# Optimization experiments

Hardware: AMD Instinct MI355X
Metric: run time of the kernel (lower is better)

The kernel has to match this reference:

```python
"""One post-norm DeepNorm hybrid decoder layer (DEPTH=1).

Residual stream h (BATCH, SEQ, D_MODEL) is the normalised input of every mixer.
Token-mixing sub-layer (parallel branches, Griffin-style gated merge):
  proj = h @ w_in -> [pool channels | SSD z | SSD xBC | SSD dt | 2 gate logits]
  branch A: causal multi-scale average pooling minus identity (windows 2/4/8/16
            on four channel groups, cumulative-sum form), per-group linear map,
            per-channel scale                                  -> D_MODEL wide
  branch B: Mamba-2 SSD (depthwise causal conv on x/B/C, grouped B/C, chunked
            scan, SiLU-gated RMSNorm), projected 2*D_MODEL -> D_MODEL
  merged = sigmoid(g_A) * y_A + sigmoid(g_B) * y_B ; mix = merged @ w_out
  h <- LayerNorm(alpha * h + mix)
Channel mixer: h <- LayerNorm(alpha * h + relu(h @ w_up)^2 @ w_down)
Input x: (BATCH, SEQ, D_MODEL) float32.  Output: (BATCH, SEQ, D_MODEL).
"""
import jax, jax.numpy as jnp
from jax import lax
import numpy as np

D_MODEL = 1024
BATCH = 32
SEQ = 2048
DEPTH = 1

POOL_WIDTH = D_MODEL
POOL_WINDOWS = (2, 4, 8, 16)
POOL_GROUPS = len(POOL_WINDOWS)
POOL_GROUP_WIDTH = POOL_WIDTH // POOL_GROUPS
SSD_EXPAND = 2
SSD_INNER = SSD_EXPAND * D_MODEL
SSD_HEAD_DIM = 64
SSD_HEADS = SSD_INNER // SSD_HEAD_DIM
SSD_GROUPS = 8
SSD_HEADS_PER_GROUP = SSD_HEADS // SSD_GROUPS
SSD_STATE = 128
SSD_CONV = 4
SSD_CHUNK = 256
SSD_CONV_DIM = SSD_INNER + 2 * SSD_GROUPS * SSD_STATE
SSD_NORM_GROUP = SSD_INNER // SSD_GROUPS
D_FF = 4 * D_MODEL
N_BRANCHES = 2
OFF_POOL = POOL_WIDTH
OFF_Z = OFF_POOL + SSD_INNER
OFF_XBC = OFF_Z + SSD_CONV_DIM
OFF_DT = OFF_XBC + SSD_HEADS
IN_PROJ_WIDTH = OFF_DT + N_BRANCHES * D_MODEL
DEEPNORM_ALPHA = (2.0 * DEPTH) ** 0.25
DEEPNORM_BETA = (8.0 * DEPTH) ** -0.25
LN_EPS = 1e-5
RMS_EPS = 1e-5


def layer_norm(x, g, b):
    xf = x.astype(jnp.float32)
    mu = jnp.mean(xf, axis=-1, keepdims=True)
    var = jnp.mean(jnp.square(xf - mu), axis=-1, keepdims=True)
    return ((xf - mu) * lax.rsqrt(var + LN_EPS) * g + b).astype(x.dtype)


def causal_multiscale_pool(u):
    """u (B,S,POOL_WIDTH) -> trailing-window mean minus token, (B,S,G,Cg) f32."""
    bsz, s, _ = u.shape
    uf = u.astype(jnp.float32).reshape(bsz, s, POOL_GROUPS, POOL_GROUP_WIDTH)
    cs = jnp.cumsum(uf, axis=1)
    pos = jnp.arange(1, s + 1, dtype=jnp.float32)
    outs = []
    for gi, w in enumerate(POOL_WINDOWS):
        csg = cs[:, :, gi]
        lag = jnp.pad(csg, ((0, 0), (w, 0), (0, 0)))[:, :s]
        cnt = jnp.minimum(pos, float(w))[None, :, None]
        outs.append((csg - lag) / cnt)
    pooled = jnp.stack(outs, axis=2)
    return pooled - uf


def causal_depthwise_conv(u, w, b):
    """u (B,S,C), w (K,C), b (C,): y_t = sum_k w_k * u_{t-K+1+k} + b."""
    k_width = w.shape[0]
    s = u.shape[1]
    up = jnp.pad(u, ((0, 0), (k_width - 1, 0), (0, 0)))
    y = up[:, 0:s] * w[0]
    for k in range(1, k_width):
        y = y + up[:, k:k + s] * w[k]
    return y + b


def segsum_exp(a):
    """a (..., T) -> L (..., T, T), L[i,j] = exp(sum_{j<k<=i} a_k) for i>=j else 0."""
    t = a.shape[-1]
    cs = jnp.cumsum(a, axis=-1)
    seg = cs[..., :, None] - cs[..., None, :]
    mask = jnp.tril(jnp.ones((t, t), dtype=bool))
    return jnp.exp(jnp.where(mask, seg, -jnp.inf))


def ssd_chunked(xdt, da, bm, cm):
    """Mamba-2 SSD over chunks.
    xdt (B,S,G,R,P) = x*dt ; da (B,S,G,R) = A*dt ; bm, cm (B,S,G,N).
    Returns y (B,S,G,R,P) with h_t = exp(da_t) h_{t-1} + B_t xdt_t^T, y_t = h_t C_t.
    """
    bsz, s = xdt.shape[:2]
    n_chunks = -(-s // SSD_CHUNK)
    pad = n_chunks * SSD_CHUNK - s

    def to_chunks(t):
        t = jnp.pad(t, ((0, 0), (0, pad)) + ((0, 0),) * (t.ndim - 2))
        return t.reshape((bsz, n_chunks, SSD_CHUNK) + t.shape[2:])

    xc, ac, bc, cc = to_chunks(xdt), to_chunks(da), to_chunks(bm), to_chunks(cm)
    a_cs = jnp.cumsum(ac, axis=2)
    lmat = segsum_exp(jnp.moveaxis(ac, 2, -1))
    cb = jnp.einsum('bclgn,bcsgn->bcgls', cc, bc)
    y_diag = jnp.einsum('bcgls,bcgrls,bcsgrp->bclgrp', cb, lmat, xc)
    decay_to_end = jnp.exp(a_cs[:, :, -1:] - a_cs)
    states = jnp.einsum('bclgn,bclgr,bclgrp->bcgrpn', bc, decay_to_end, xc)
    chunk_decay = jnp.exp(a_cs[:, :, -1])

    def step(h, inp):
        s_c, d_c = inp
        return d_c[..., None, None] * h + s_c, h

    h0 = jnp.zeros_like(states[:, 0])
    _, prev = lax.scan(step, h0, (jnp.moveaxis(states, 1, 0), jnp.moveaxis(chunk_decay, 1, 0)))
    prev = jnp.moveaxis(prev, 0, 1)
    y_off = jnp.einsum('bclgn,bcgrpn,bclgr->bclgrp', cc, prev, jnp.exp(a_cs))
    y = (y_diag + y_off).reshape((bsz, n_chunks * SSD_CHUNK) + xdt.shape[2:])
    return y[:, :s]


def hybrid_layer(h, w_in, b_gates, conv_w, conv_b, dt_bias, a_log, d_skip,
                 ssd_norm_w, w_ssd_proj, w_pool_group, pool_scale, w_out,
                 ln1_g, ln1_b, w_up, w_down, ln2_g, ln2_b):
    bsz, s, _ = h.shape
    proj = h @ w_in
    u_pool, z, xbc, dt_raw, gate_logits = jnp.split(
        proj, [OFF_POOL, OFF_Z, OFF_XBC, OFF_DT], axis=-1)
    gates = jax.nn.sigmoid((gate_logits + b_gates).astype(jnp.float32))
    gates = gates.reshape(bsz, s, N_BRANCHES, D_MODEL)

    pooled = causal_multiscale_pool(u_pool)
    y_pool = jnp.einsum('bsgc,gcd->bsgd', pooled, w_pool_group)
    y_pool = y_pool.reshape(bsz, s, POOL_WIDTH) * pool_scale

    xbc = jax.nn.silu(causal_depthwise_conv(xbc, conv_w, conv_b))
    xs, bm, cm = jnp.split(xbc, [SSD_INNER, SSD_INNER + SSD_GROUPS * SSD_STATE], axis=-1)
    xs = xs.astype(jnp.float32).reshape(bsz, s, SSD_GROUPS, SSD_HEADS_PER_GROUP, SSD_HEAD_DIM)
    bm = bm.astype(jnp.float32).reshape(bsz, s, SSD_GROUPS, SSD_STATE)
    cm = cm.astype(jnp.float32).reshape(bsz, s, SSD_GROUPS, SSD_STATE)
    dt = jax.nn.softplus(dt_raw.astype(jnp.float32) + dt_bias)
    dt = dt.reshape(bsz, s, SSD_GROUPS, SSD_HEADS_PER_GROUP)
    a = -jnp.exp(a_log.astype(jnp.float32)).reshape(SSD_GROUPS, SSD_HEADS_PER_GROUP)
    d = d_skip.astype(jnp.float32).reshape(SSD_GROUPS, SSD_HEADS_PER_GROUP)
    y = ssd_chunked(xs * dt[..., None], dt * a, bm, cm) + d[..., None] * xs
    y = y.reshape(bsz, s, SSD_INNER)
    yg = (y * jax.nn.silu(z.astype(jnp.float32))).reshape(bsz, s, SSD_GROUPS, SSD_NORM_GROUP)
    yg = yg * lax.rsqrt(jnp.mean(jnp.square(yg), axis=-1, keepdims=True) + RMS_EPS)
    yg = yg.reshape(bsz, s, SSD_INNER) * ssd_norm_w
    y_ssd = yg.astype(h.dtype) @ w_ssd_proj

    merged = gates[:, :, 0] * y_pool + gates[:, :, 1] * y_ssd
    mix = merged.astype(h.dtype) @ w_out
    h = layer_norm(DEEPNORM_ALPHA * h + mix, ln1_g, ln1_b)

    ff = jnp.square(jax.nn.relu(h @ w_up)) @ w_down
    h = layer_norm(DEEPNORM_ALPHA * h + ff, ln2_g, ln2_b)
    return h


def setup_inputs(seed: int = 0) -> dict:
    key = jax.random.key(seed)
    ks = jax.random.split(key, 20)
    nrm = lambda k, shape: jax.random.normal(k, shape, dtype=jnp.float32)
    x = nrm(ks[0], (BATCH, SEQ, D_MODEL))
    w_in = nrm(ks[1], (DEPTH, D_MODEL, IN_PROJ_WIDTH)) * D_MODEL ** -0.5
    b_gates = 0.1 * nrm(ks[2], (DEPTH, N_BRANCHES * D_MODEL))
    conv_w = nrm(ks[3], (DEPTH, SSD_CONV, SSD_CONV_DIM)) * SSD_CONV ** -0.5
    conv_b = 0.02 * nrm(ks[4], (DEPTH, SSD_CONV_DIM))
    dt0 = jnp.exp(jax.random.uniform(ks[5], (DEPTH, SSD_HEADS), dtype=jnp.float32,
                                     minval=np.log(1e-3), maxval=np.log(1e-1)))
    dt_bias = dt0 + jnp.log(-jnp.expm1(-dt0))
    a_log = jnp.log(jax.random.uniform(ks[6], (DEPTH, SSD_HEADS), dtype=jnp.float32,
                                       minval=1.0, maxval=16.0))
    d_skip = 1.0 + 0.1 * nrm(ks[7], (DEPTH, SSD_HEADS))
    ssd_norm_w = 1.0 + 0.02 * nrm(ks[8], (DEPTH, SSD_INNER))
    w_ssd_proj = nrm(ks[9], (DEPTH, SSD_INNER, D_MODEL)) * SSD_INNER ** -0.5
    w_pool_group = nrm(ks[10], (DEPTH, POOL_GROUPS, POOL_GROUP_WIDTH, POOL_GROUP_WIDTH)) * POOL_GROUP_WIDTH ** -0.5
    pool_scale = 1.0 + 0.02 * nrm(ks[11], (DEPTH, POOL_WIDTH))
    w_out = nrm(ks[12], (DEPTH, D_MODEL, D_MODEL)) * (D_MODEL ** -0.5 * DEEPNORM_BETA)
    ln1_g = 1.0 + 0.02 * nrm(ks[13], (DEPTH, D_MODEL))
    ln1_b = 0.02 * nrm(ks[14], (DEPTH, D_MODEL))
    w_up = nrm(ks[15], (DEPTH, D_MODEL, D_FF)) * D_MODEL ** -0.5
    w_down = nrm(ks[16], (DEPTH, D_FF, D_MODEL)) * (D_FF ** -0.5 * DEEPNORM_BETA)
    ln2_g = 1.0 + 0.02 * nrm(ks[17], (DEPTH, D_MODEL))
    ln2_b = 0.02 * nrm(ks[18], (DEPTH, D_MODEL))
    return {"x": x, "w_in": w_in, "b_gates": b_gates, "conv_w": conv_w, "conv_b": conv_b,
            "dt_bias": dt_bias, "a_log": a_log, "d_skip": d_skip, "ssd_norm_w": ssd_norm_w,
            "w_ssd_proj": w_ssd_proj, "w_pool_group": w_pool_group, "pool_scale": pool_scale,
            "w_out": w_out, "ln1_g": ln1_g, "ln1_b": ln1_b, "w_up": w_up, "w_down": w_down,
            "ln2_g": ln2_g, "ln2_b": ln2_b}


def reference(x, w_in, b_gates, conv_w, conv_b, dt_bias, a_log, d_skip, ssd_norm_w,
              w_ssd_proj, w_pool_group, pool_scale, w_out, ln1_g, ln1_b, w_up, w_down,
              ln2_g, ln2_b):
    h = x
    for layer in range(DEPTH):
        h = hybrid_layer(h, w_in[layer], b_gates[layer], conv_w[layer], conv_b[layer],
                         dt_bias[layer], a_log[layer], d_skip[layer], ssd_norm_w[layer],
                         w_ssd_proj[layer], w_pool_group[layer], pool_scale[layer],
                         w_out[layer], ln1_g[layer], ln1_b[layer], w_up[layer],
                         w_down[layer], ln2_g[layer], ln2_b[layer])
    return h
```

## Files before the change

kernel.hip:

```cpp
#include <hip/hip_runtime.h>
#include <hip/hip_cooperative_groups.h>
#include <cstdio>
namespace cg = cooperative_groups;

#define LAS __attribute__((address_space(3)))
typedef unsigned short bf16_t;
typedef short bf16x8 __attribute__((ext_vector_type(8)));
typedef float f32x4 __attribute__((ext_vector_type(4)));
typedef float f32x2 __attribute__((ext_vector_type(2)));
typedef unsigned u32x4 __attribute__((ext_vector_type(4)));
typedef unsigned u32x2 __attribute__((ext_vector_type(2)));

constexpr int T_TOK = 65536, SEQ = 2048, DM = 1024, DFF = 4096;
constexpr int N1 = 6400;
constexpr int N2 = 3072;
constexpr float ALPHA = 1.189207115002721f;
constexpr float LN_EPS = 1e-5f, RMS_EPS = 1e-5f;
constexpr size_t MiB = 1024ull * 1024ull;
constexpr size_t WS_RA = 0;
constexpr size_t WS_RB = 512 * MiB;
constexpr size_t WS_RC = 768 * MiB;
constexpr size_t WS_DT = 896 * MiB;
constexpr size_t WS_W  = 904 * MiB;
constexpr size_t WS_WIN1 = WS_W;
// ... 10 lines not shown
struct Params { const float* in[19]; float* out; unsigned char* ws; int ph_lo, ph_hi; };

__device__ __forceinline__ unsigned cvt_pk_bf16(float lo, float hi) { unsigned r; asm volatile("v_cvt_pk_bf16_f32 %0, %1, %2" : "=v"(r) : "v"(lo), "v"(hi)); return r; }
__device__ __forceinline__ float bf_lo(unsigned u) { return __uint_as_float(u << 16); }
__device__ __forceinline__ float bf_hi(unsigned u) { return __uint_as_float(u & 0xffff0000u); }
__device__ __forceinline__ float bf2f(bf16_t b) { return __uint_as_float(((unsigned)b) << 16); }
__device__ __forceinline__ float sigmoidf_(float v) { return __builtin_amdgcn_rcpf(1.0f + __expf(-v)); }
__device__ __forceinline__ float siluf_(float v) { return v * __builtin_amdgcn_rcpf(1.0f + __expf(-v)); }
__device__ __forceinline__ float softplusf_(float v) { return fmaxf(v, 0.f) + log1pf(__expf(-fabsf(v))); }
__device__ __forceinline__ u32x4 pack8(f32x4 a, f32x4 b) { u32x4 w; w.x = cvt_pk_bf16(a[0], a[1]); w.y = cvt_pk_bf16(a[2], a[3]); w.z = cvt_pk_bf16(b[0], b[1]); w.w = cvt_pk_bf16(b[2], b[3]); return w; }
__device__ __forceinline__ void unpack8(u32x4 w, f32x4& a, f32x4& b) { a = (f32x4){bf_lo(w.x), bf_hi(w.x), bf_lo(w.y), bf_hi(w.y)}; b = (f32x4){bf_lo(w.z), bf_hi(w.z), bf_lo(w.w), bf_hi(w.w)}; }

namespace pg8 {
constexpr int BM = 256, BK = 64, HALF = 128, HTB = HALF * BK * 2, STAGE_BYTES = 8 * HTB, NXCD = 8, WGM = 8;
__device__ __forceinline__ int lds_byte(int r, int c) { const int st = (r >> 4) * 2 + (c >> 5), rr = r & 15, cc = c & 31, ob = rr * 64 + cc * 2; return st * 1024 + (ob ^ (((ob >> 9) & 1) << 5)); }
__device__ __forceinline__ void stage_rc(int b, int& R, int& C) { const int st = b / 1024, sb = b % 1024, swz = sb ^ (((sb >> 9) & 1) << 5); R = (st >> 1) * 16 + swz / 64; C = (st & 1) * 32 + (swz % 64) / 2; }
__device__ __forceinline__ int perm32(int rho) { const int n = rho >> 4, i = rho & 15; return 8 * (i >> 2) + 4 * n + (i & 3); }
struct Unit { int pm, pn; };
struct Gemm { const bf16_t* A; const bf16_t* Bt; int M, N, K, lda, ldb, a_pn_bytes; };
struct StaticOrder {
    int nM, nN, nwg, G, c;
    __device__ void init(int M, int N, int G_, int c_) { nM = M / BM; nN = N / BM; nwg = nM * nN; G = G_; c = c_; }
    __device__ bool next(int i, Unit& u) const {
        const long L = (long)i * G + c; if (L >= nwg) return false;
        int wgid = (int)L; { const int q = nwg / NXCD, r = nwg % NXCD, xcd = wgid % NXCD, off = wgid / NXCD; wgid = (xcd < r ? xcd * (q + 1) : r * (q + 1) + (xcd - r) * q) + off; }
        const int nig = WGM * nN, gid = wgid / nig, fm = gid * WGM, gsz = (nM - fm) < WGM ? (nM - fm) : WGM;
        u.pm = fm + ((wgid % nig) % gsz); u.pn = (wgid % nig) / gsz; return true;
    }
};

template <int OFF> __device__ __forceinline__ void ds_rd128(bf16x8& dst, unsigned addr) { asm volatile("ds_read_b128 %0, %1 offset:%2" : "=v"(dst) : "v"(addr), "n"(OFF)); }
template <class Epi>
__device__ __forceinline__ void gemm_phase(LAS unsigned char* lds, const Gemm g, const StaticOrder& S, const Epi& E) {
    const int tid = threadIdx.x, wid = __builtin_amdgcn_readfirstlane(tid >> 6), lane = tid & 63, wr = wid >> 2, wc = wid & 3, fr = lane & 15, fq = lane >> 4;
    const int K = g.K, nt = K / BK;
    unsigned voffA[2], voffB[2];
#pragma unroll
    for (int i = 0; i < 2; ++i) { int R, C; stage_rc(tid * 16 + i * 8192, R, C); const int Rb = Epi::PERM ? ((R & ~31) + perm32(R & 31)) : R;
        voffA[i] = (unsigned)(R * g.lda + C) * 2u; voffB[i] = (unsigned)(Rb * g.ldb + C) * 2u; }
    const size_t kstep = (size_t)(BK * 2);
    const size_t hsA = (size_t)HALF * g.lda * 2, hsB = (size_t)HALF * g.ldb * 2;
    const size_t tsA = 2 * hsA, tsB = 2 * hsB;
    const unsigned ldsw = (unsigned)wid * 1024u;
    const int aoff = lds_byte(wr * 64 + fr, fq * 8), boff = lds_byte(wc * 32 + fr, fq * 8);
    const unsigned aaddr = (unsigned)(unsigned long long)(lds + aoff), baddr = (unsigned)(unsigned long long)(lds + 4 * HTB + boff);
#define PG8_SA(b, h) (((b) * 2 + (h)) * HTB)
#define PG8_SB(b, h) ((4 + (b) * 2 + (h)) * HTB)
#define PG8_STAGE(bufoff, gbase, voff) do { _Pragma("unroll") for (int _i = 0; _i < 2; ++_i) \
        __builtin_amdgcn_global_load_lds((const unsigned*)((const char*)(gbase) + (voff)[_i]), (LAS unsigned*)(lds + (bufoff) + ldsw + _i * 8192), 16, 0, 0); } while (0)
#define PG8_LDA(dst, b, h) do { _Pragma("unroll") for (int m = 0; m < 4; ++m) _Pragma("unroll") for (int k = 0; k < 2; ++k) dst[m][k] = *(const LAS bf16x8*)(lds + PG8_SA(b, h) + aoff + m * 2048 + k * 1024); } while (0)
#define PG8_LDB(dst, b, h) do { _Pragma("unroll") for (int n = 0; n < 2; ++n) _Pragma("unroll") for (int k = 0; k < 2; ++k) dst[n][k] = *(const LAS bf16x8*)(lds + PG8_SB(b, h) + boff + n * 2048 + k * 1024); } while (0)
#define PG8_MMA(ai, bj, At, Bt) do { __builtin_amdgcn_s_setprio(1); _Pragma("unroll") for (int m = 0; m < 4; ++m) _Pragma("unroll") for (int n = 0; n < 2; ++n) _Pragma("unroll") for (int k = 0; k < 2; ++k) \
        acc[ai][bj][m][n] = __builtin_amdgcn_mfma_f32_16x16x32_bf16(Bt[n][k], At[m][k], acc[ai][bj][m][n], 0, 0, 0); __builtin_amdgcn_s_setprio(0); } while (0)
#define PG8_RDA(dst, b, h) do { ds_rd128<PG8_SA(b, h) + 0 * 2048>(dst[0][0], aaddr); ds_rd128<PG8_SA(b, h) + 1 * 2048>(dst[1][0], aaddr); ds_rd128<PG8_SA(b, h) + 2 * 2048>(dst[2][0], aaddr); ds_rd128<PG8_SA(b, h) + 3 * 2048>(dst[3][0], aaddr); \
        ds_rd128<PG8_SA(b, h) + 0 * 2048 + 1024>(dst[0][1], aaddr); ds_rd128<PG8_SA(b, h) + 1 * 2048 + 1024>(dst[1][1], aaddr); ds_rd128<PG8_SA(b, h) + 2 * 2048 + 1024>(dst[2][1], aaddr); ds_rd128<PG8_SA(b, h) + 3 * 2048 + 1024>(dst[3][1], aaddr); } while (0)
#define PG8_RDB(dst, b, h) do { ds_rd128<PG8_SA(b, h)>(dst[0][0], baddr); ds_rd128<PG8_SA(b, h) + 2048>(dst[1][0], baddr); ds_rd128<PG8_SA(b, h) + 1024>(dst[0][1], baddr); ds_rd128<PG8_SA(b, h) + 2048 + 1024>(dst[1][1], baddr); } while (0)
#define PG8_WAITA(n, F, k) asm volatile("s_waitcnt lgkmcnt(" #n ")" : "+v"(F[0][k]), "+v"(F[1][k]), "+v"(F[2][k]), "+v"(F[3][k]) :: "memory")
#define PG8_WAITB(n, F, k) asm volatile("s_waitcnt lgkmcnt(" #n ")" : "+v"(F[0][k]), "+v"(F[1][k]) :: "memory")
#define PG8_WAITAB(n, FA, FB) asm volatile("s_waitcnt lgkmcnt(" #n ")" : "+v"(FA[0][0]), "+v"(FA[1][0]), "+v"(FA[2][0]), "+v"(FA[3][0]), "+v"(FB[0][0]), "+v"(FB[1][0]), "+v"(FB[0][1]), "+v"(FB[1][1]) :: "memory")
#define PG8_MMAK(ai, bj, At, Bt, k) do { _Pragma("unroll") for (int m = 0; m < 4; ++m) _Pragma("unroll") for (int n = 0; n < 2; ++n) \
        acc[ai][bj][m][n] = __builtin_amdgcn_mfma_f32_16x16x32_bf16(Bt[n][k], At[m][k], acc[ai][bj][m][n], 0, 0, 0); } while (0)
#define PG8_PRIO(x) __builtin_amdgcn_s_setprio(x)
#define PG8_WAIT_V(n) asm volatile("s_waitcnt vmcnt(" #n ")" ::: "memory")
#define PG8_WAIT_L(n) asm volatile("s_waitcnt lgkmcnt(" #n ")" ::: "memory")
#define PG8_BAR __builtin_amdgcn_s_barrier()
#define PG8_SCHED __builtin_amdgcn_sched_barrier(0)
    Unit cur, nxt; int ui = 0;
// ... 106 lines not shown
                for (int m = 0; m < 4; ++m) { float* rowp = dtb + (size_t)(row0 + ai * HALF + m * 16) * 32 + c0;
                    f32x4 v0 = acc[ai][0][m][0] + b0, v1 = acc[ai][0][m][1] + b1;
#pragma unroll
                    for (int j = 0; j < 4; ++j) { v0[j] = softplusf_(v0[j]); v1[j] = softplusf_(v1[j]); }
                    *(f32x4*)rowp = v0; *(f32x4*)(rowp + 4) = v1; }
        }
    }
};
struct EpiG2 {
    static constexpr bool PERM = true;
    bf16_t* upool; bf16_t* gates; const float* b_gates;
    __device__ __forceinline__ void operator()(AccRef acc, const Unit& u, int wr, int wc, int fr, int fq) const {
        const int row0 = u.pm * BM + wr * 64 + fr, pn = u.pn;
        const bool act = pn >= 4;
        bf16_t* base = act ? gates : upool; const int ld = act ? 2048 : 1024; const int colt = act ? (pn - 4) * 256 : pn * 256;
        const int col0 = colt + wc * 32 + 8 * fq;
        f32x4 bv[2][2];
#pragma unroll
        for (int bj = 0; bj < 2; ++bj)
#pragma unroll
            for (int n = 0; n < 2; ++n) bv[bj][n] = act ? *(const f32x4*)(b_gates + col0 + bj * HALF + 4 * n) : (f32x4){0.f, 0.f, 0.f, 0.f};
#pragma unroll
        for (int ai = 0; ai < 2; ++ai)
#pragma unroll
            for (int m = 0; m < 4; ++m) { bf16_t* rowp = base + (size_t)(row0 + ai * HALF + m * 16) * ld + col0;
#pragma unroll
                for (int bj = 0; bj < 2; ++bj) { f32x4 v0 = acc[ai][bj][m][0] + bv[bj][0], v1 = acc[ai][bj][m][1] + bv[bj][1];
                    if (act) {
#pragma unroll
                        for (int j = 0; j < 4; ++j) { v0[j] = sigmoidf_(v0[j]); v1[j] = sigmoidf_(v1[j]); } }
                    *(u32x4*)(rowp + bj * HALF) = pack8(v0, v1); } }
    }
};
struct EpiPool {
    static constexpr bool PERM = true;
    bf16_t* merged; const bf16_t* gates;
    __device__ __forceinline__ void operator()(AccRef acc, const Unit& u, int wr, int wc, int fr, int fq) const {
        const int row0 = u.pm * BM + wr * 64 + fr; const int col0 = u.pn * 256 + wc * 32 + 8 * fq;
        u32x4 gw[2][4][2];
#pragma unroll
        for (int ai = 0; ai < 2; ++ai)
#pragma unroll
            for (int m = 0; m < 4; ++m)
#pragma unroll
                for (int bj = 0; bj < 2; ++bj) gw[ai][m][bj] = *(const u32x4*)(gates + (size_t)(row0 + ai * HALF + m * 16) * 2048 + col0 + bj * HALF);
#pragma unroll
        for (int ai = 0; ai < 2; ++ai)
#pragma unroll
            for (int m = 0; m < 4; ++m) { const size_t row = (size_t)(row0 + ai * HALF + m * 16);
#pragma unroll
                for (int bj = 0; bj < 2; ++bj) { f32x4 g0, g1; unpack8(gw[ai][m][bj], g0, g1);
                    const f32x4 v0 = acc[ai][bj][m][0] * g0, v1 = acc[ai][bj][m][1] * g1;
                    *(u32x4*)(merged + row * 1024 + col0 + bj * HALF) = pack8(v0, v1); } }
    }
};
struct EpiSsd {
    static constexpr bool PERM = true;
    bf16_t* merged; const bf16_t* gates;
    __device__ __forceinline__ void operator()(AccRef acc, const Unit& u, int wr, int wc, int fr, int fq) const {
        const int row0 = u.pm * BM + wr * 64 + fr; const int col0 = u.pn * 256 + wc * 32 + 8 * fq;
#pragma unroll
        for (int ai = 0; ai < 2; ++ai) {
            u32x4 gw[4][2], pw[4][2];
#pragma unroll
            for (int m = 0; m < 4; ++m)
#pragma unroll
                for (int bj = 0; bj < 2; ++bj) { const size_t row = (size_t)(row0 + ai * HALF + m * 16);
                    gw[m][bj] = *(const u32x4*)(gates + row * 2048 + 1024 + col0 + bj * HALF); pw[m][bj] = *(const u32x4*)(merged + row * 1024 + col0 + bj * HALF); }
#pragma unroll
            for (int m = 0; m < 4; ++m) { const size_t row = (size_t)(row0 + ai * HALF + m * 16);
#pragma unroll
                for (int bj = 0; bj < 2; ++bj) { f32x4 g0, g1, p0, p1; unpack8(gw[m][bj], g0, g1); unpack8(pw[m][bj], p0, p1);
                    const f32x4 v0 = p0 + acc[ai][bj][m][0] * g0, v1 = p1 + acc[ai][bj][m][1] * g1;
                    *(u32x4*)(merged + row * 1024 + col0 + bj * HALF) = pack8(v0, v1); } }
            asm volatile("" ::: "memory");
        }
    }
};
struct EpiUp {
    static constexpr bool PERM = true;
    bf16_t* upb;
    __device__ __forceinline__ void operator()(AccRef acc, const Unit& u, int wr, int wc, int fr, int fq) const {
        const int row0 = u.pm * BM + wr * 64 + fr; const int col0 = u.pn * 256 + wc * 32 + 8 * fq;
#pragma unroll
        for (int ai = 0; ai < 2; ++ai)
#pragma unroll
            for (int m = 0; m < 4; ++m) { bf16_t* rowp = upb + (size_t)(row0 + ai * HALF + m * 16) * DFF + col0;
#pragma unroll
                for (int bj = 0; bj < 2; ++bj) { f32x4 v0 = acc[ai][bj][m][0], v1 = acc[ai][bj][m][1];
#pragma unroll
                    for (int j = 0; j < 4; ++j) { const float a = fmaxf(v0[j], 0.f), b = fmaxf(v1[j], 0.f); v0[j] = a * a; v1[j] = b * b; }
                    *(u32x4*)(rowp + bj * HALF) = pack8(v0, v1); } }
    }
};
struct EpiOut {
    static constexpr bool PERM = true;
    const float* x; bf16_t* v;
    __device__ __forceinline__ void operator()(AccRef acc, const Unit& u, int wr, int wc, int fr, int fq) const {
        const int row0 = u.pm * BM + wr * 64 + fr, col0 = u.pn * BM + wc * 32 + 8 * fq;
#pragma unroll
        for (int ai = 0; ai < 2; ++ai) {
            f32x4 xv[4][2][2];
#pragma unroll
            for (int m = 0; m < 4; ++m)
#pragma unroll
// ... 166 lines not shown
template <int CTRL> __device__ __forceinline__ float dpp_add(float v) { return v + __builtin_bit_cast(float, __builtin_amdgcn_update_dpp(0, __builtin_bit_cast(int, v), CTRL, 0xf, 0xf, false)); }
__device__ __forceinline__ float row16_sum(float v) { v = dpp_add<0xB1>(v); v = dpp_add<0x4E>(v); v = dpp_add<0x124>(v); v = dpp_add<0x128>(v); return v; }
__device__ __forceinline__ f32x4 unpack4(u32x2 w) { return (f32x4){bf_lo(w.x), bf_hi(w.x), bf_lo(w.y), bf_hi(w.y)}; }

__device__ void phase_ssd(const Params& p, LAS unsigned char* sm) {
    unsigned char* ws = p.ws;
    const bf16_t* xbc = (const bf16_t*)(ws + WS_RA); bf16_t* zy = (bf16_t*)(ws + WS_RB); const float* dtb = (const float*)(ws + WS_DT);
    const float* conv_w = p.in[3]; const float* conv_b = p.in[4]; const float* a_log = p.in[6]; const float* d_skip = p.in[7]; const float* norm_w = p.in[8];
    const int tid = threadIdx.x, lane = tid & 63, w = __builtin_amdgcn_readfirstlane(tid >> 6), c = lane & 15, q = lane >> 4;
    const int r = w >> 1, ph = w & 1;
    const int tq = tid >> 7, ch0 = (tid & 127) * 4;
    LAS float* ACS = (LAS float*)(sm + O_ACS); LAS float* DTV = (LAS float*)(sm + O_DT); LAS float* WG = (LAS float*)(sm + O_WG); LAS float* EA = (LAS float*)(sm + O_EA);
    LAS float* SSQ = (LAS float*)(sm + O_SSQ); LAS float* RSTD = (LAS float*)(sm + O_RSTD);
    for (int item = blockIdx.x; item < 256; item += gridDim.x) {
        const int b = item >> 3, g = item & 7;
#define SSD_GCOL(CH) ((CH) < 256 ? g * 256 + (CH) : ((CH) < 384 ? 1792 + g * 128 + (CH) : 2688 + g * 128 + (CH)))
        { const int gcol = SSD_GCOL(ch0);
        __syncthreads();
        if (tq == 0) {
#pragma unroll
            for (int k = 0; k < 4; ++k) *(LAS f32x4*)(sm + O_CW + (k * 512 + ch0) * 4) = *(const f32x4*)(conv_w + k * 4096 + gcol);
            *(LAS f32x4*)(sm + O_CW + (4 * 512 + ch0) * 4) = *(const f32x4*)(conv_b + gcol); }
        __syncthreads(); }
        const float d_r = d_skip[g * 4 + r];
        const float a_w = -__expf(a_log[g * 4 + (w & 3)]);
        const int prow0 = r * 64 + ph * 32 + c;
        const float nw0 = norm_w[g * 256 + prow0], nw1 = norm_w[g * 256 + prow0 + 16];
        f32x4 accH[8][2];
#pragma unroll
        for (int nt = 0; nt < 8; ++nt)
#pragma unroll
            for (int pt = 0; pt < 2; ++pt) accH[nt][pt] = (f32x4){0.f, 0.f, 0.f, 0.f};
        u32x2 raw[19]; u32x4 zr[4]; float dtn = 0.f;
#define SSD_ISSUE_RAW(SUBN) do { int sn_ = (SUBN); asm volatile("" : "+s"(sn_)); int tid_ = tid; asm volatile("" : "+v"(tid_)); const int ch_ = (tid_ & 127) * 4; const int gc_ = SSD_GCOL(ch_); \
            const int sl0_ = sn_ * 64 + (tid_ >> 7) * 16 - 3; const bf16_t* rp_ = xbc + ((size_t)b * SEQ + (sl0_ < 0 ? 0 : sl0_)) * 4096 + gc_; \
            _Pragma("unroll") for (int i = 0; i < 19; ++i) { const int sl = sl0_ + i; \
                const u32x2 v = *(const u32x2*)(rp_ + (sl0_ < 0 ? (i < 3 ? 0 : i - 3) : i) * 4096); raw[i].x = sl < 0 ? 0u : v.x; raw[i].y = sl < 0 ? 0u : v.y; } } while (0)
#define SSD_ISSUE_Z(SUBN) do { int sn_ = (SUBN); asm volatile("" : "+s"(sn_)); int tid_ = tid; asm volatile("" : "+v"(tid_)); \
            const bf16_t* zp_ = zy + ((size_t)b * SEQ + (size_t)sn_ * 64 + (tid_ >> 5)) * 2048 + g * 256 + (tid_ & 31) * 8; \
            _Pragma("unroll") for (int k = 0; k < 4; ++k) zr[k] = *(const u32x4*)(zp_ + (size_t)k * 16 * 2048); \
            if (w < 4) dtn = dtb[((size_t)b * SEQ + (size_t)sn_ * 64 + lane) * 32 + g * 4 + w]; } while (0)
#define SSD_ISSUE(SUBN) do { SSD_ISSUE_RAW(SUBN); SSD_ISSUE_Z(SUBN); } while (0)
        SSD_ISSUE(0);
#pragma unroll 1
        for (int sub = 0; sub < SEQ / 64; ++sub) {
            const size_t t0 = (size_t)b * SEQ + (size_t)sub * 64;
            {
                const f32x4 cw0 = *(const LAS f32x4*)(sm + O_CW + ch0 * 4), cw1 = *(const LAS f32x4*)(sm + O_CW + (512 + ch0) * 4), cw2 = *(const LAS f32x4*)(sm + O_CW + (1024 + ch0) * 4),
                            cw3 = *(const LAS f32x4*)(sm + O_CW + (1536 + ch0) * 4), cbv = *(const LAS f32x4*)(sm + O_CW + (2048 + ch0) * 4);
                f32x4 u0 = unpack4(raw[0]), u1 = unpack4(raw[1]), u2 = unpack4(raw[2]);
                unsigned tr[4][8]; f32x4 pv = {0.f, 0.f, 0.f, 0.f};
                LAS unsigned char* nb = ch0 < 384 ? sm + O_BN + (ch0 - 256) * 2 : sm + O_CN + (ch0 - 384) * 2;
#pragma unroll
                for (int i = 0; i < 16; ++i) {
                    const f32x4 u3 = unpack4(raw[i + 3]);
                    f32x4 y = cbv + cw0 * u0 + cw1 * u1 + cw2 * u2 + cw3 * u3;
#pragma unroll
                    for (int j = 0; j < 4; ++j) y[j] = siluf_(y[j]);
                    if (ch0 >= 256) *(LAS u32x2*)(nb + (tq * 16 + i) * SN_STR) = (u32x2){cvt_pk_bf16(y[0], y[1]), cvt_pk_bf16(y[2], y[3])};
                    if (i & 1) {
#pragma unroll
                        for (int j = 0; j < 4; ++j) tr[j][i >> 1] = cvt_pk_bf16(pv[j], y[j]); }
                    else pv = y;
                    u0 = u1; u1 = u2; u2 = u3;
                }
                if (ch0 < 384) {
                    LAS unsigned char* tb = ch0 < 256 ? sm + O_XT + ch0 * SX_STR : sm + O_BT + (ch0 - 256) * SX_STR;
#pragma unroll
                    for (int j = 0; j < 4; ++j) { *(LAS u32x4*)(tb + j * SX_STR + tq * 32) = (u32x4){tr[j][0], tr[j][1], tr[j][2], tr[j][3]};
                        *(LAS u32x4*)(tb + j * SX_STR + tq * 32 + 16) = (u32x4){tr[j][4], tr[j][5], tr[j][6], tr[j][7]}; }
                }
            }
            if (w < 4) {
                const float dt = dtn; float x = dt * a_w;
#pragma unroll
// ... 43 lines not shown
                for (int pt = 0; pt < 2; ++pt) xf[ks][pt] = *(const LAS bf16x8*)(sm + O_XT + (prow0 + 16 * pt) * SX_STR + (32 * ks + 8 * q) * 2);
#pragma unroll
            for (int lt = 0; lt < 4; ++lt)
#pragma unroll
                for (int ks = 0; ks < 2; ++ks) {
                    if (ks == 1 && lt < 2) continue;
                    const int l = 16 * lt + c; const float acl = ACS[r * 64 + l];
                    const LAS float* cbp = (const LAS float*)(sm + O_CB + l * SN_STR) + 32 * ks + 8 * q;
                    const f32x4 cb0 = *(const LAS f32x4*)cbp, cb1 = *(const LAS f32x4*)(cbp + 4);
                    const f32x4 as0 = *(const LAS f32x4*)(ACS + r * 64 + 32 * ks + 8 * q), as1 = *(const LAS f32x4*)(ACS + r * 64 + 32 * ks + 8 * q + 4);
                    const f32x4 d0 = *(const LAS f32x4*)(DTV + r * 64 + 32 * ks + 8 * q), d1 = *(const LAS f32x4*)(DTV + r * 64 + 32 * ks + 8 * q + 4);
                    f32x4 m0, m1;
#pragma unroll
                    for (int j = 0; j < 4; ++j) { const int s0 = 32 * ks + 8 * q + j, s1 = s0 + 4;
                        m0[j] = (s0 <= l) ? cb0[j] * __expf(acl - as0[j]) * d0[j] : 0.f;
                        m1[j] = (s1 <= l) ? cb1[j] * __expf(acl - as1[j]) * d1[j] : 0.f; }
                    const bf16x8 mf = __builtin_bit_cast(bf16x8, pack8(m0, m1));
#pragma unroll
                    for (int pt = 0; pt < 2; ++pt) accY[lt][pt] = MFMA16(mf, xf[ks][pt], accY[lt][pt]);
                }
#pragma unroll
            for (int lt = 0; lt < 4; ++lt) {
#pragma unroll
                for (int pt = 0; pt < 2; ++pt) { const int prow = prow0 + 16 * pt;
                    const f32x4 xv = unpack4(*(const LAS u32x2*)(sm + O_XT + prow * SX_STR + (16 * lt + 4 * q) * 2));
#pragma unroll
                    for (int rg = 0; rg < 4; ++rg) { const int l = 16 * lt + 4 * q + rg; const float zv = bf2f(*(const LAS bf16_t*)(sm + O_ZT + l * SZ_STR + prow * 2));
                        accY[lt][pt][rg] = (accY[lt][pt][rg] + d_r * xv[rg]) * zv; } }
                f32x4 sv;
#pragma unroll
                for (int rg = 0; rg < 4; ++rg) sv[rg] = row16_sum(accY[lt][0][rg] * accY[lt][0][rg] + accY[lt][1][rg] * accY[lt][1][rg]);
                if (c == 0) *(LAS f32x4*)(SSQ + w * 64 + 16 * lt + 4 * q) = sv;
            }
            SSD_ISSUE_RAW(sub + 1 < SEQ / 64 ? sub + 1 : sub);
            {
                const float dec = __expf(ACS[r * 64 + 63]);
#pragma unroll
                for (int nt = 0; nt < 8; ++nt)
#pragma unroll
                    for (int pt = 0; pt < 2; ++pt) accH[nt][pt] *= dec;
                bf16x8 xw[2][2];
#pragma unroll
                for (int ks = 0; ks < 2; ++ks) { const f32x4 w0 = *(const LAS f32x4*)(WG + r * 64 + 32 * ks + 8 * q), w1 = *(const LAS f32x4*)(WG + r * 64 + 32 * ks + 8 * q + 4);
#pragma unroll
                    for (int pt = 0; pt < 2; ++pt) { f32x4 a, bq; unpack8(__builtin_bit_cast(u32x4, xf[ks][pt]), a, bq); xw[ks][pt] = __builtin_bit_cast(bf16x8, pack8(a * w0, bq * w1)); } }
#pragma unroll
                for (int nt = 0; nt < 8; ++nt)
#pragma unroll
                    for (int ks = 0; ks < 2; ++ks) { const bf16x8 bfr = *(const LAS bf16x8*)(sm + O_BT + (16 * nt + c) * SX_STR + (32 * ks + 8 * q) * 2);
#pragma unroll
                        for (int pt = 0; pt < 2; ++pt) accH[nt][pt] = MFMA16(bfr, xw[ks][pt], accH[nt][pt]); }
            }
            SSD_ISSUE_Z(sub + 1 < SEQ / 64 ? sub + 1 : sub);
            __syncthreads();
            { float s = 0.f;
#pragma unroll
              for (int k = 0; k < 8; ++k) s += SSQ[k * 64 + lane];
              LAS float* RSW = (LAS float*)(sm + O_RSW) + w * 64;
              RSW[lane] = rsqrtf(s * (1.0f / 256.0f) + RMS_EPS);
#pragma unroll
              for (int lt = 0; lt < 4; ++lt) { const f32x4 rs = *(const LAS f32x4*)(RSW + 16 * lt + 4 * q);
#pragma unroll
                for (int pt = 0; pt < 2; ++pt) { const float nw = pt ? nw1 : nw0;
#pragma unroll
                    for (int rg = 0; rg < 4; ++rg) { const int l = 16 * lt + 4 * q + rg;
                        *(LAS bf16_t*)(sm + O_ZT + l * SZ_STR + (prow0 + 16 * pt) * 2) = (bf16_t)(cvt_pk_bf16(accY[lt][pt][rg] * rs[rg] * nw, 0.f) & 0xffffu); } } }
#pragma unroll
              for (int k = 0; k < 4; ++k) { const int row = (lane >> 2) + 16 * k, pc = lane & 3;
                *(u32x4*)(zy + (t0 + row) * 2048 + g * 256 + r * 64 + ph * 32 + pc * 8) = *(const LAS u32x4*)(sm + O_ZT + row * SZ_STR + (r * 64 + ph * 32 + pc * 8) * 2); }
            }
        }
    }
}

template <int W>
__device__ __forceinline__ void pool_task(const bf16_t* __restrict__ colp, bf16_t* __restrict__ outp, int t0, int s0) {
    constexpr int RUN = 16, H = W - 1;
    u32x4 rw[RUN + H];
#pragma unroll
    for (int j = 0; j < RUN + H; ++j) { int tt = t0 - H + j; tt = tt < 0 ? 0 : tt; rw[j] = *(const u32x4*)(colp + (size_t)tt * 1024); }
    f32x4 S0 = {0.f, 0.f, 0.f, 0.f}, S1 = {0.f, 0.f, 0.f, 0.f};
#pragma unroll
    for (int j = 1; j <= H; ++j) { f32x4 a, b; unpack8(rw[H - j], a, b); const bool ok = (s0 - j >= 0); S0 += ok ? a : (f32x4){0.f, 0.f, 0.f, 0.f}; S1 += ok ? b : (f32x4){0.f, 0.f, 0.f, 0.f}; }
#pragma unroll
    for (int tt = 0; tt < RUN; ++tt) { const int s = s0 + tt;
        f32x4 a, b; unpack8(rw[H + tt], a, b); S0 += a; S1 += b;
        const float inv = 1.0f / (float)(s + 1 < W ? s + 1 : W);
        *(u32x4*)(outp + (size_t)(t0 + tt) * 1024) = pack8(S0 * inv - a, S1 * inv - b);
        f32x4 c, d; unpack8(rw[tt], c, d);
        if (s - W + 1 >= 0) { S0 -= c; S1 -= d; } }
}
__device__ void phase_pool(const Params& p) {
    const bf16_t* up = (const bf16_t*)(p.ws + WS_RA); bf16_t* pooled = (bf16_t*)(p.ws + WS_RA + 384 * MiB);
    const int ntask = (T_TOK / 16) * 128;
    for (int idx = blockIdx.x * blockDim.x + threadIdx.x; idx < ntask; idx += gridDim.x * blockDim.x) {
        const int widx = __builtin_amdgcn_readfirstlane(idx >> 6), gi = widx & 3;
        const int vec = gi * 32 + (idx & 31), run = (widx >> 2) * 2 + ((idx >> 5) & 1);
        const int t0 = run * 16, s0 = t0 & (SEQ - 1);
        const bf16_t* colp = up + vec * 8; bf16_t* outp = pooled + vec * 8;
        if (gi == 0) pool_task<2>(colp, outp, t0, s0); else if (gi == 1) pool_task<4>(colp, outp, t0, s0);
        else if (gi == 2) pool_task<8>(colp, outp, t0, s0); else pool_task<16>(colp, outp, t0, s0);
    }
}

template <bool OUT_BF16>
__device__ void phase_ln(const bf16_t* __restrict__ src, void* __restrict__ dst, const float* __restrict__ gam, const float* __restrict__ bet) {
    const int lane = threadIdx.x & 63, wv = threadIdx.x >> 6;
    f32x4 gv[4], bv[4];
#pragma unroll
    for (int i = 0; i < 2; ++i) { gv[2 * i] = *(const f32x4*)(gam + lane * 8 + 512 * i); gv[2 * i + 1] = *(const f32x4*)(gam + lane * 8 + 512 * i + 4);
        bv[2 * i] = *(const f32x4*)(bet + lane * 8 + 512 * i); bv[2 * i + 1] = *(const f32x4*)(bet + lane * 8 + 512 * i + 4); }
    for (int row0 = (blockIdx.x * 8 + wv) * 4; row0 < T_TOK; row0 += gridDim.x * 8 * 4) {
        u32x4 rw[4][2];
#pragma unroll
        for (int rr = 0; rr < 4; ++rr)
#pragma unroll
            for (int i = 0; i < 2; ++i) rw[rr][i] = *(const u32x4*)(src + (size_t)(row0 + rr) * DM + lane * 8 + 512 * i);
#pragma unroll
        for (int rr = 0; rr < 4; ++rr) {
            f32x4 v[4]; unpack8(rw[rr][0], v[0], v[1]); unpack8(rw[rr][1], v[2], v[3]);
            float s = 0.f;
#pragma unroll
            for (int i = 0; i < 4; ++i) s += (v[i][0] + v[i][1]) + (v[i][2] + v[i][3]);
#pragma unroll
            for (int o = 32; o >= 1; o >>= 1) s += __shfl_xor(s, o);
            const float mu = s * (1.0f / 1024.0f); float q = 0.f;
#pragma unroll
            for (int i = 0; i < 4; ++i) { v[i] -= mu; q += (v[i][0] * v[i][0] + v[i][1] * v[i][1]) + (v[i][2] * v[i][2] + v[i][3] * v[i][3]); }
#pragma unroll
            for (int o = 32; o >= 1; o >>= 1) q += __shfl_xor(q, o);
            const float rstd = rsqrtf(q * (1.0f / 1024.0f) + LN_EPS);
#pragma unroll
            for (int i = 0; i < 2; ++i) { const f32x4 o0 = v[2 * i] * rstd * gv[2 * i] + bv[2 * i], o1 = v[2 * i + 1] * rstd * gv[2 * i + 1] + bv[2 * i + 1];
                if (OUT_BF16) *(u32x4*)((bf16_t*)dst + (size_t)(row0 + rr) * DM + lane * 8 + 512 * i) = pack8(o0, o1);
                else { float* op = (float*)dst + (size_t)(row0 + rr) * DM + lane * 8 + 512 * i; *(f32x4*)op = o0; *(f32x4*)(op + 4) = o1; } }
// ... 4 lines not shown
__global__ void __launch_bounds__(512, 2) mega(Params p) {
    extern __shared__ __attribute__((aligned(16))) unsigned char lds_raw[];
    LAS unsigned char* lds = (LAS unsigned char*)lds_raw;
    cg::grid_group grid = cg::this_grid();
    unsigned char* ws = p.ws;
    const int G = gridDim.x, c = blockIdx.x;
#ifndef PHMASK
#define PHMASK 0x7ff
#endif
#define IN(k) (((PHMASK >> (k)) & 1) && p.ph_lo <= (k) && (k) < p.ph_hi)
#define SEAM(k) do { if (IN(k) && IN((k) + 1)) grid.sync(); } while (0)
    if (IN(0)) phase0(p, lds_raw);
    SEAM(0);
    if (IN(1)) {
        pg8::Gemm g{(const bf16_t*)(ws + WS_RC), (const bf16_t*)(ws + WS_WIN1), T_TOK, N1, 1024, 1024, 1024, 0};
        pg8::StaticOrder S; S.init(T_TOK, N1, G, c);
        pg8::EpiG1 E{(bf16_t*)(ws + WS_RB), (bf16_t*)(ws + WS_RA), (float*)(ws + WS_DT), p.in[5]};
        pg8::gemm_phase<pg8::EpiG1>(lds, g, S, E);
    }
    SEAM(1);
    #ifdef SSD_SIMPLE
    if (IN(2)) phase_ssd_simple(p, lds_raw);
#else
    if (IN(2)) phase_ssd(p, lds);
#endif
    SEAM(2);
    if (IN(3)) {
        pg8::Gemm g{(const bf16_t*)(ws + WS_RC), (const bf16_t*)(ws + WS_WIN2), T_TOK, N2, 1024, 1024, 1024, 0};
        pg8::StaticOrder S; S.init(T_TOK, N2, G, c);
        pg8::EpiG2 E{(bf16_t*)(ws + WS_RA), (bf16_t*)(ws + WS_RA + 128 * MiB), p.in[2]};
        pg8::gemm_phase<pg8::EpiG2>(lds, g, S, E);
    }
    SEAM(3);
    if (IN(4)) phase_pool(p);
    SEAM(4);
    if (IN(5)) {
        bf16_t* merged = (bf16_t*)(ws + WS_RC); const bf16_t* gates = (const bf16_t*)(ws + WS_RA + 128 * MiB);
        pg8::StaticOrder S; S.init(T_TOK, 1024, G, c);
#ifndef NO_P5A
        { pg8::Gemm g{(const bf16_t*)(ws + WS_RA + 384 * MiB), (const bf16_t*)(ws + WS_WP), T_TOK, 1024, 256, 1024, 256, 512};
          pg8::EpiPool E{merged, gates};
          pg8::gemm_phase<pg8::EpiPool>(lds, g, S, E); }
#endif
#ifndef NO_P5B
        { pg8::Gemm g{(const bf16_t*)(ws + WS_RB), (const bf16_t*)(ws + WS_WSSD), T_TOK, 1024, 2048, 2048, 2048, 0};
          pg8::EpiSsd E{merged, gates};
          pg8::gemm_phase<pg8::EpiSsd>(lds, g, S, E); }
#endif
    }
    SEAM(5);
    if (IN(6)) {
        pg8::Gemm g{(const bf16_t*)(ws + WS_RC), (const bf16_t*)(ws + WS_WOUT), T_TOK, 1024, 1024, 1024, 1024, 0};
        pg8::StaticOrder S; S.init(T_TOK, 1024, G, c);
        pg8::EpiOut E{p.in[0], (bf16_t*)(ws + WS_RB)};
        pg8::gemm_phase<pg8::EpiOut>(lds, g, S, E);
    }
    SEAM(6);
    if (IN(7)) phase_ln<true>((const bf16_t*)(ws + WS_RB), (void*)(ws + WS_RC), p.in[13], p.in[14]);
    SEAM(7);
    if (IN(8)) {
        pg8::Gemm g{(const bf16_t*)(ws + WS_RC), (const bf16_t*)(ws + WS_WUP), T_TOK, DFF, 1024, 1024, 1024, 0};
        pg8::StaticOrder S; S.init(T_TOK, DFF, G, c);
        pg8::EpiUp E{(bf16_t*)(ws + WS_RA)};
        pg8::gemm_phase<pg8::EpiUp>(lds, g, S, E);
    }
    SEAM(8);
    if (IN(9)) {
        pg8::Gemm g{(const bf16_t*)(ws + WS_RA), (const bf16_t*)(ws + WS_WDN), T_TOK, 1024, DFF, DFF, DFF, 0};
        pg8::StaticOrder S; S.init(T_TOK, 1024, G, c);
        pg8::EpiDown E{(const bf16_t*)(ws + WS_RC), (bf16_t*)(ws + WS_RB)};
        pg8::gemm_phase<pg8::EpiDown>(lds, g, S, E);
    }
    SEAM(9);
    if (IN(10)) phase_ln<false>((const bf16_t*)(ws + WS_RB), (void*)p.out, p.in[17], p.in[18]);
#undef IN
#undef SEAM
}

#ifndef DUPMASK
#define DUPMASK 0
#endif
// ... 29 lines not shown
```

Baseline: 3.562 ms.

## Fuse pooling into merge phase and alternate pool/SSD GEMM order per block

Removes the separate pooling phase and its grid-wide barrier. Each block now computes the pooled tiles it needs right before its pool GEMM. Odd and even blocks run the pool and SSD projection GEMMs in opposite order, so the two kinds of work overlap across the device. The epilogues are templated so whichever GEMM runs first writes `merged` without reading it, and the second accumulates. It also merges the split SSD raw/z prefetch back into a single issue point and adds a compiler barrier on threadIdx. The risk is a race if the pool tile mapping does not match the GEMM tile mapping across blocks, plus changed latency hiding in the SSD loop.

```diff
diff --git a/kernel.hip b/kernel.hip
--- a/kernel.hip
+++ b/kernel.hip
@@ -66,7 +66,8 @@
 template <int OFF> __device__ __forceinline__ void ds_rd128(bf16x8& dst, unsigned addr) { asm volatile("ds_read_b128 %0, %1 offset:%2" : "=v"(dst) : "v"(addr), "n"(OFF)); }
 template <class Epi>
 __device__ __forceinline__ void gemm_phase(LAS unsigned char* lds, const Gemm g, const StaticOrder& S, const Epi& E) {
-    const int tid = threadIdx.x, wid = __builtin_amdgcn_readfirstlane(tid >> 6), lane = tid & 63, wr = wid >> 2, wc = wid & 3, fr = lane & 15, fq = lane >> 4;
+    int tid_l = threadIdx.x; asm volatile("" : "+v"(tid_l));
+    const int tid = tid_l, wid = __builtin_amdgcn_readfirstlane(tid >> 6), lane = tid & 63, wr = wid >> 2, wc = wid & 3, fr = lane & 15, fq = lane >> 4;
     const int K = g.K, nt = K / BK;
     unsigned voffA[2], voffB[2];
 #pragma unroll
@@ -239,29 +240,30 @@
                     *(u32x4*)(rowp + bj * HALF) = pack8(v0, v1); } }
     }
 };
-struct EpiPool {
+template <bool FIRST> struct EpiPool {
     static constexpr bool PERM = true;
     bf16_t* merged; const bf16_t* gates;
     __device__ __forceinline__ void operator()(AccRef acc, const Unit& u, int wr, int wc, int fr, int fq) const {
         const int row0 = u.pm * BM + wr * 64 + fr; const int col0 = u.pn * 256 + wc * 32 + 8 * fq;
-        u32x4 gw[2][4][2];
-#pragma unroll
-        for (int ai = 0; ai < 2; ++ai)
+#pragma unroll
+        for (int ai = 0; ai < 2; ++ai) {
+            u32x4 gw[4][2], pw[4][2];
 #pragma unroll
             for (int m = 0; m < 4; ++m)
 #pragma unroll
-                for (int bj = 0; bj < 2; ++bj) gw[ai][m][bj] = *(const u32x4*)(gates + (size_t)(row0 + ai * HALF + m * 16) * 2048 + col0 + bj * HALF);
-#pragma unroll
-        for (int ai = 0; ai < 2; ++ai)
+                for (int bj = 0; bj < 2; ++bj) { const size_t row = (size_t)(row0 + ai * HALF + m * 16);
+                    gw[m][bj] = *(const u32x4*)(gates + row * 2048 + col0 + bj * HALF); if (!FIRST) pw[m][bj] = *(const u32x4*)(merged + row * 1024 + col0 + bj * HALF); }
 #pragma unroll
             for (int m = 0; m < 4; ++m) { const size_t row = (size_t)(row0 + ai * HALF + m * 16);
 #pragma unroll
-                for (int bj = 0; bj < 2; ++bj) { f32x4 g0, g1; unpack8(gw[ai][m][bj], g0, g1);
-                    const f32x4 v0 = acc[ai][bj][m][0] * g0, v1 = acc[ai][bj][m][1] * g1;
+                for (int bj = 0; bj < 2; ++bj) { f32x4 g0, g1, p0 = {0.f, 0.f, 0.f, 0.f}, p1 = {0.f, 0.f, 0.f, 0.f}; unpack8(gw[m][bj], g0, g1); if (!FIRST) unpack8(pw[m][bj], p0, p1);
+                    const f32x4 v0 = p0 + acc[ai][bj][m][0] * g0, v1 = p1 + acc[ai][bj][m][1] * g1;
                     *(u32x4*)(merged + row * 1024 + col0 + bj * HALF) = pack8(v0, v1); } }
+            asm volatile("" ::: "memory");
+        }
     }
 };
-struct EpiSsd {
+template <bool FIRST> struct EpiSsd {
     static constexpr bool PERM = true;
     bf16_t* merged; const bf16_t* gates;
     __device__ __forceinline__ void operator()(AccRef acc, const Unit& u, int wr, int wc, int fr, int fq) const {
@@ -273,11 +275,11 @@
             for (int m = 0; m < 4; ++m)
 #pragma unroll
                 for (int bj = 0; bj < 2; ++bj) { const size_t row = (size_t)(row0 + ai * HALF + m * 16);
-                    gw[m][bj] = *(const u32x4*)(gates + row * 2048 + 1024 + col0 + bj * HALF); pw[m][bj] = *(const u32x4*)(merged + row * 1024 + col0 + bj * HALF); }
+                    gw[m][bj] = *(const u32x4*)(gates + row * 2048 + 1024 + col0 + bj * HALF); if (!FIRST) pw[m][bj] = *(const u32x4*)(merged + row * 1024 + col0 + bj * HALF); }
 #pragma unroll
             for (int m = 0; m < 4; ++m) { const size_t row = (size_t)(row0 + ai * HALF + m * 16);
 #pragma unroll
-                for (int bj = 0; bj < 2; ++bj) { f32x4 g0, g1, p0, p1; unpack8(gw[m][bj], g0, g1); unpack8(pw[m][bj], p0, p1);
+                for (int bj = 0; bj < 2; ++bj) { f32x4 g0, g1, p0 = {0.f, 0.f, 0.f, 0.f}, p1 = {0.f, 0.f, 0.f, 0.f}; unpack8(gw[m][bj], g0, g1); if (!FIRST) unpack8(pw[m][bj], p0, p1);
                     const f32x4 v0 = p0 + acc[ai][bj][m][0] * g0, v1 = p1 + acc[ai][bj][m][1] * g1;
                     *(u32x4*)(merged + row * 1024 + col0 + bj * HALF) = pack8(v0, v1); } }
             asm volatile("" ::: "memory");
@@ -510,15 +512,13 @@
 #pragma unroll
             for (int pt = 0; pt < 2; ++pt) accH[nt][pt] = (f32x4){0.f, 0.f, 0.f, 0.f};
         u32x2 raw[19]; u32x4 zr[4]; float dtn = 0.f;
-#define SSD_ISSUE_RAW(SUBN) do { int sn_ = (SUBN); asm volatile("" : "+s"(sn_)); int tid_ = tid; asm volatile("" : "+v"(tid_)); const int ch_ = (tid_ & 127) * 4; const int gc_ = SSD_GCOL(ch_); \
+#define SSD_ISSUE(SUBN) do { int sn_ = (SUBN); asm volatile("" : "+s"(sn_)); int tid_ = tid; asm volatile("" : "+v"(tid_)); const int ch_ = (tid_ & 127) * 4; const int gc_ = SSD_GCOL(ch_); \
             const int sl0_ = sn_ * 64 + (tid_ >> 7) * 16 - 3; const bf16_t* rp_ = xbc + ((size_t)b * SEQ + (sl0_ < 0 ? 0 : sl0_)) * 4096 + gc_; \
             _Pragma("unroll") for (int i = 0; i < 19; ++i) { const int sl = sl0_ + i; \
-                const u32x2 v = *(const u32x2*)(rp_ + (sl0_ < 0 ? (i < 3 ? 0 : i - 3) : i) * 4096); raw[i].x = sl < 0 ? 0u : v.x; raw[i].y = sl < 0 ? 0u : v.y; } } while (0)
-#define SSD_ISSUE_Z(SUBN) do { int sn_ = (SUBN); asm volatile("" : "+s"(sn_)); int tid_ = tid; asm volatile("" : "+v"(tid_)); \
+                const u32x2 v = *(const u32x2*)(rp_ + (sl0_ < 0 ? (i < 3 ? 0 : i - 3) : i) * 4096); raw[i].x = sl < 0 ? 0u : v.x; raw[i].y = sl < 0 ? 0u : v.y; } \
             const bf16_t* zp_ = zy + ((size_t)b * SEQ + (size_t)sn_ * 64 + (tid_ >> 5)) * 2048 + g * 256 + (tid_ & 31) * 8; \
             _Pragma("unroll") for (int k = 0; k < 4; ++k) zr[k] = *(const u32x4*)(zp_ + (size_t)k * 16 * 2048); \
             if (w < 4) dtn = dtb[((size_t)b * SEQ + (size_t)sn_ * 64 + lane) * 32 + g * 4 + w]; } while (0)
-#define SSD_ISSUE(SUBN) do { SSD_ISSUE_RAW(SUBN); SSD_ISSUE_Z(SUBN); } while (0)
         SSD_ISSUE(0);
 #pragma unroll 1
         for (int sub = 0; sub < SEQ / 64; ++sub) {
@@ -628,7 +628,6 @@
                 for (int rg = 0; rg < 4; ++rg) sv[rg] = row16_sum(accY[lt][0][rg] * accY[lt][0][rg] + accY[lt][1][rg] * accY[lt][1][rg]);
                 if (c == 0) *(LAS f32x4*)(SSQ + w * 64 + 16 * lt + 4 * q) = sv;
             }
-            SSD_ISSUE_RAW(sub + 1 < SEQ / 64 ? sub + 1 : sub);
             {
                 const float dec = __expf(ACS[r * 64 + 63]);
 #pragma unroll
@@ -647,7 +646,7 @@
 #pragma unroll
                         for (int pt = 0; pt < 2; ++pt) accH[nt][pt] = MFMA16(bfr, xw[ks][pt], accH[nt][pt]); }
             }
-            SSD_ISSUE_Z(sub + 1 < SEQ / 64 ? sub + 1 : sub);
+            SSD_ISSUE(sub + 1 < SEQ / 64 ? sub + 1 : sub);
             __syncthreads();
             { float s = 0.f;
 #pragma unroll
@@ -669,9 +668,9 @@
     }
 }
 
-template <int W>
+template <int W, int RUN = 16>
 __device__ __forceinline__ void pool_task(const bf16_t* __restrict__ colp, bf16_t* __restrict__ outp, int t0, int s0) {
-    constexpr int RUN = 16, H = W - 1;
+    constexpr int H = W - 1;
     u32x4 rw[RUN + H];
 #pragma unroll
     for (int j = 0; j < RUN + H; ++j) { int tt = t0 - H + j; tt = tt < 0 ? 0 : tt; rw[j] = *(const u32x4*)(colp + (size_t)tt * 1024); }
@@ -686,17 +685,14 @@
         f32x4 c, d; unpack8(rw[tt], c, d);
         if (s - W + 1 >= 0) { S0 -= c; S1 -= d; } }
 }
-__device__ void phase_pool(const Params& p) {
+__device__ __forceinline__ void pool_tile(const Params& p, int pm, int g) {
     const bf16_t* up = (const bf16_t*)(p.ws + WS_RA); bf16_t* pooled = (bf16_t*)(p.ws + WS_RA + 384 * MiB);
-    const int ntask = (T_TOK / 16) * 128;
-    for (int idx = blockIdx.x * blockDim.x + threadIdx.x; idx < ntask; idx += gridDim.x * blockDim.x) {
-        const int widx = __builtin_amdgcn_readfirstlane(idx >> 6), gi = widx & 3;
-        const int vec = gi * 32 + (idx & 31), run = (widx >> 2) * 2 + ((idx >> 5) & 1);
-        const int t0 = run * 16, s0 = t0 & (SEQ - 1);
-        const bf16_t* colp = up + vec * 8; bf16_t* outp = pooled + vec * 8;
-        if (gi == 0) pool_task<2>(colp, outp, t0, s0); else if (gi == 1) pool_task<4>(colp, outp, t0, s0);
-        else if (gi == 2) pool_task<8>(colp, outp, t0, s0); else pool_task<16>(colp, outp, t0, s0);
-    }
+    int tl = threadIdx.x; asm volatile("" : "+v"(tl));
+    const int vec = g * 32 + (tl & 31), run = tl >> 5;
+    const int t0 = pm * 256 + run * 16, s0 = t0 & (SEQ - 1);
+    const bf16_t* colp = up + vec * 8; bf16_t* outp = pooled + vec * 8;
+    if (g == 0) pool_task<2>(colp, outp, t0, s0); else if (g == 1) pool_task<4>(colp, outp, t0, s0);
+    else if (g == 2) pool_task<8>(colp, outp, t0, s0); else { pool_task<16, 8>(colp, outp, t0, s0); pool_task<16, 8>(colp, outp, t0 + 8, s0 + 8); }
 }
 
 template <bool OUT_BF16>
@@ -767,21 +763,22 @@
         pg8::gemm_phase<pg8::EpiG2>(lds, g, S, E);
     }
     SEAM(3);
-    if (IN(4)) phase_pool(p);
-    SEAM(4);
     if (IN(5)) {
         bf16_t* merged = (bf16_t*)(ws + WS_RC); const bf16_t* gates = (const bf16_t*)(ws + WS_RA + 128 * MiB);
         pg8::StaticOrder S; S.init(T_TOK, 1024, G, c);
-#ifndef NO_P5A
-        { pg8::Gemm g{(const bf16_t*)(ws + WS_RA + 384 * MiB), (const bf16_t*)(ws + WS_WP), T_TOK, 1024, 256, 1024, 256, 512};
-          pg8::EpiPool E{merged, gates};
-          pg8::gemm_phase<pg8::EpiPool>(lds, g, S, E); }
-#endif
-#ifndef NO_P5B
-        { pg8::Gemm g{(const bf16_t*)(ws + WS_RB), (const bf16_t*)(ws + WS_WSSD), T_TOK, 1024, 2048, 2048, 2048, 0};
-          pg8::EpiSsd E{merged, gates};
-          pg8::gemm_phase<pg8::EpiSsd>(lds, g, S, E); }
-#endif
+        const pg8::Gemm gp{(const bf16_t*)(ws + WS_RA + 384 * MiB), (const bf16_t*)(ws + WS_WP), T_TOK, 1024, 256, 1024, 256, 512};
+        const pg8::Gemm gs{(const bf16_t*)(ws + WS_RB), (const bf16_t*)(ws + WS_WSSD), T_TOK, 1024, 2048, 2048, 2048, 0};
+        if ((c & 1) == 0) {
+            { pg8::Unit u; for (int i = 0; S.next(i, u); ++i) pool_tile(p, u.pm, u.pn); }
+            __syncthreads();
+            { pg8::EpiPool<true> E{merged, gates}; pg8::gemm_phase<pg8::EpiPool<true>>(lds, gp, S, E); }
+            { pg8::EpiSsd<false> E{merged, gates}; pg8::gemm_phase<pg8::EpiSsd<false>>(lds, gs, S, E); }
+        } else {
+            { pg8::EpiSsd<true> E{merged, gates}; pg8::gemm_phase<pg8::EpiSsd<true>>(lds, gs, S, E); }
+            { pg8::Unit u; for (int i = 0; S.next(i, u); ++i) pool_tile(p, u.pm, u.pn); }
+            __syncthreads();
+            { pg8::EpiPool<false> E{merged, gates}; pg8::gemm_phase<pg8::EpiPool<false>>(lds, gp, S, E); }
+        }
     }
     SEAM(5);
     if (IN(6)) {
```

Result: no change. 3.531 ms (-0.9%).
